# Performance work log

Hardware: AMD Instinct MI355X
Metric: run time of the kernel (lower is better)

## Reference

```python
import math
import jax, jax.numpy as jnp
from jax import lax

D_MODEL = 2048
BATCH = 2
SEQ = 4096
DEPTH = 4

N_EVEN = (DEPTH + 1) // 2
N_ODD = DEPTH // 2

S5_WIDTH = D_MODEL // 2
RWKV_WIDTH = D_MODEL - S5_WIDTH
S5_GROUP = 16
S5_GROUPS = S5_WIDTH // S5_GROUP
S5_STATE = 64
S5_DT_MIN = 0.001
S5_DT_MAX = 0.1
RWKV_HEAD = 64
RWKV_HEADS = RWKV_WIDTH // RWKV_HEAD
RWKV_W_RANK = 64
RWKV_A_RANK = 64
RWKV_G_RANK = 160
EVEN_IN = S5_WIDTH + 3 * RWKV_WIDTH + RWKV_W_RANK + RWKV_A_RANK + RWKV_G_RANK
SHIFT_COLS = EVEN_IN - S5_WIDTH
GN_EPS = 64e-5

LRU_WIDTH = D_MODEL
LRU_BLOCKS = 8
LRU_BLOCK = LRU_WIDTH // LRU_BLOCKS
CONV_WIDTH = 4
LRU_C = 8.0

D_FF = -(-8 * D_MODEL // (3 * 256)) * 256
NORM_EPS = 1e-6


def rms_norm(x, g):
    xf = x.astype(jnp.float32)
    y = xf * lax.rsqrt(jnp.mean(xf * xf, axis=-1, keepdims=True) + NORM_EPS)
    return (y * g.astype(jnp.float32)).astype(x.dtype)


def token_shift(z):
    return jnp.pad(z, ((0, 0), (1, 0), (0, 0)))[:, :-1]


def complex_linear_combine(e1, e2):
    a1r, a1i, b1r, b1i = e1
    a2r, a2i, b2r, b2i = e2
    ar = a1r * a2r - a1i * a2i
    ai = a1r * a2i + a1i * a2r
    br = a2r * b1r - a2i * b1i + b2r
    bi = a2r * b1i + a2i * b1r + b2i
    return ar, ai, br, bi


def real_linear_combine(e1, e2):
    a1, b1 = e1
    a2, b2 = e2
    return a1 * a2, a2 * b1 + b2


def s5_mixer(u, lam_re, lam_im, log_dt, b_re, b_im, c_re, c_im, d_skip, w_glu):
    f32 = jnp.float32
    bsz, t_len, _ = u.shape
    uf = u.astype(f32).reshape(bsz, t_len, S5_GROUPS, S5_GROUP)
    dt = jnp.exp(log_dt.astype(f32))[:, None]
    lr = lam_re.astype(f32)
    li = lam_im.astype(f32)
    mag = jnp.exp(lr * dt)
    abar_re = mag * jnp.cos(li * dt)
    abar_im = mag * jnp.sin(li * dt)
    den = lr * lr + li * li
    nr = abar_re - 1.0
    ni = abar_im
    gam_re = (nr * lr + ni * li) / den
    gam_im = (ni * lr - nr * li) / den
    br_ = b_re.astype(f32)
    bi_ = b_im.astype(f32)
    bb_re = gam_re[..., None] * br_ - gam_im[..., None] * bi_
    bb_im = gam_re[..., None] * bi_ + gam_im[..., None] * br_
    bu_re = jnp.einsum('btgc,gpc->tbgp', uf, bb_re)
    bu_im = jnp.einsum('btgc,gpc->tbgp', uf, bb_im)
    a_re = jnp.broadcast_to(abar_re, (t_len, 1, S5_GROUPS, S5_STATE))
    a_im = jnp.broadcast_to(abar_im, (t_len, 1, S5_GROUPS, S5_STATE))
    _, _, s_re, s_im = lax.associative_scan(
        complex_linear_combine, (a_re, a_im, bu_re, bu_im), axis=0)
    y = (jnp.einsum('tbgp,gcp->btgc', s_re, c_re.astype(f32))
         - jnp.einsum('tbgp,gcp->btgc', s_im, c_im.astype(f32)))
    y = y + d_skip.astype(f32).reshape(S5_GROUPS, S5_GROUP) * uf
    y = jax.nn.gelu(y.reshape(bsz, t_len, S5_WIDTH)).astype(u.dtype)
    return y * jax.nn.sigmoid(y @ w_glu)


def rwkv7_mixer(r, k, v, w_lr, a_lr, g_lr, w0, w2, a0, a2, g2, k_k, k_a, r_k,
                lnx_w, lnx_b):
    f32 = jnp.float32
    bsz, t_len, _ = r.shape
    r, k, v = r.astype(f32), k.astype(f32), v.astype(f32)
    w = -jax.nn.softplus(-(w0.astype(f32) + jnp.tanh(w_lr.astype(f32)) @ w2.astype(f32))) - 0.5
    decay = jnp.exp(-jnp.exp(w))
    a = jax.nn.sigmoid(a0.astype(f32) + a_lr.astype(f32) @ a2.astype(f32))
    g = jax.nn.sigmoid(g_lr.astype(f32)) @ g2.astype(f32)
    hs = (bsz, t_len, RWKV_HEADS, RWKV_HEAD)
    kk = (k * k_k.astype(f32)).reshape(hs)
    kk = kk * lax.rsqrt(jnp.maximum(jnp.sum(kk * kk, -1, keepdims=True), 1e-24))
    k = k * (1.0 + (a - 1.0) * k_a.astype(f32))
    rh, kh, vh = r.reshape(hs), k.reshape(hs), v.reshape(hs)
    ah = a.reshape(hs)
    wh = decay.reshape(hs)
    vec_a = -kk
    vec_b = kk * ah
    tf = lambda z: jnp.swapaxes(z, 0, 1)

    def step(state, inp):
        r_t, w_t, k_t, v_t, a_t, b_t = inp
        sa = jnp.einsum('bhvk,bhk->bhv', state, a_t)
        state = (state * w_t[:, :, None, :]
                 + sa[..., None] * b_t[:, :, None, :]
                 + v_t[..., None] * k_t[:, :, None, :])
        return state, jnp.einsum('bhvk,bhk->bhv', state, r_t)

    s0 = jnp.zeros((bsz, RWKV_HEADS, RWKV_HEAD, RWKV_HEAD), f32)
    _, y = lax.scan(step, s0, (tf(rh), tf(wh), tf(kh), tf(vh), tf(vec_a), tf(vec_b)))
    y = tf(y)
    mu = jnp.mean(y, -1, keepdims=True)
    var = jnp.mean(jnp.square(y - mu), -1, keepdims=True)
    y = (y - mu) * lax.rsqrt(var + GN_EPS)
    y = y * lnx_w.astype(f32).reshape(RWKV_HEADS, RWKV_HEAD) + lnx_b.astype(f32).reshape(RWKV_HEADS, RWKV_HEAD)
    bonus = jnp.sum(rh * kh * r_k.astype(f32), -1, keepdims=True) * vh
    y = (y + bonus).reshape(bsz, t_len, RWKV_WIDTH)
    return y * g


def even_mixer(h, w_in, shift_mu, s5_lam_re, s5_lam_im, s5_log_dt, s5_b_re, s5_b_im,
               s5_c_re, s5_c_im, s5_d, s5_w_glu, rw_w0, rw_w2, rw_a0, rw_a2, rw_g2,
               rw_k_k, rw_k_a, rw_r_k, rw_lnx_w, rw_lnx_b, w_out):
    p = h @ w_in
    u = p[..., :S5_WIDTH]
    z = p[..., S5_WIDTH:]
    z = z + (token_shift(z) - z) * shift_mu
    o = 0
    r = z[..., o:o + RWKV_WIDTH]; o += RWKV_WIDTH
    k = z[..., o:o + RWKV_WIDTH]; o += RWKV_WIDTH
    v = z[..., o:o + RWKV_WIDTH]; o += RWKV_WIDTH
    w_lr = z[..., o:o + RWKV_W_RANK]; o += RWKV_W_RANK
    a_lr = z[..., o:o + RWKV_A_RANK]; o += RWKV_A_RANK
    g_lr = z[..., o:o + RWKV_G_RANK]
    y_s5 = s5_mixer(u, s5_lam_re, s5_lam_im, s5_log_dt, s5_b_re, s5_b_im,
                    s5_c_re, s5_c_im, s5_d, s5_w_glu)
    y_rw = rwkv7_mixer(r, k, v, w_lr, a_lr, g_lr, rw_w0, rw_w2, rw_a0, rw_a2, rw_g2,
                       rw_k_k, rw_k_a, rw_r_k, rw_lnx_w, rw_lnx_b)
    y = jnp.concatenate([y_s5, y_rw.astype(h.dtype)], axis=-1)
    return y @ w_out


def odd_mixer(h, w_in, conv_w, conv_b, w_r, b_r, w_i, b_i, lam, w_out):
    f32 = jnp.float32
    bsz, t_len, _ = h.shape
    p = h @ w_in
    gate = jax.nn.gelu(p[..., :LRU_WIDTH])
    xb = p[..., LRU_WIDTH:]
    xc = lax.conv_general_dilated(
        xb, conv_w.astype(xb.dtype)[:, None, :], window_strides=(1,),
        padding=[(CONV_WIDTH - 1, 0)], dimension_numbers=('NWC', 'WIO', 'NWC'),
        feature_group_count=LRU_WIDTH) + conv_b
    xf = xc.astype(f32)
    xblk = xf.reshape(bsz, t_len, LRU_BLOCKS, LRU_BLOCK)
    gr = (jnp.einsum('btnc,ncd->btnd', xblk, w_r.astype(f32)).reshape(bsz, t_len, LRU_WIDTH)
          + b_r.astype(f32))
    gi = (jnp.einsum('btnc,ncd->btnd', xblk, w_i.astype(f32)).reshape(bsz, t_len, LRU_WIDTH)
          + b_i.astype(f32))
    log_a = -LRU_C * jax.nn.sigmoid(gr) * jax.nn.softplus(-lam.astype(f32))
    a = jnp.exp(log_a)
    mult = jnp.sqrt(-jnp.expm1(2.0 * log_a))
    bx = mult * jax.nn.sigmoid(gi) * xf
    _, hseq = lax.associative_scan(real_linear_combine, (a, bx), axis=1)
    return (hseq.astype(h.dtype) * gate) @ w_out


def swiglu(h, w_gate, w_up, w_down):
    return (jax.nn.silu(h @ w_gate) * (h @ w_up)) @ w_down


def setup_inputs(seed: int = 0) -> dict:
    key = jax.random.key(seed)
    ks = iter(jax.random.split(key, 48))
    nrm = lambda shape, s: jax.random.normal(next(ks), shape, jnp.float32) * s
    uni = lambda shape, lo, hi: jax.random.uniform(next(ks), shape, jnp.float32, lo, hi)
    E, O = N_EVEN, N_ODD
    G, P, C = S5_GROUPS, S5_STATE, S5_GROUP
    a8 = uni((O, LRU_WIDTH), 0.9, 0.999)
    a_base = a8 ** (1.0 / LRU_C)
    return {
        "x": nrm((BATCH, SEQ, D_MODEL), 1.0),
        "ev_w_in": nrm((E, D_MODEL, EVEN_IN), D_MODEL ** -0.5),
        "ev_shift_mu": uni((E, SHIFT_COLS), 0.0, 1.0),
        "s5_lam_re": -0.5 + nrm((E, G, P), 0.01),
        "s5_lam_im": math.pi * jnp.arange(P, dtype=jnp.float32) + nrm((E, G, P), 0.01),
        "s5_log_dt": uni((E, G), math.log(S5_DT_MIN), math.log(S5_DT_MAX)),
        "s5_b_re": nrm((E, G, P, C), (2.0 * C) ** -0.5),
        "s5_b_im": nrm((E, G, P, C), (2.0 * C) ** -0.5),
        "s5_c_re": nrm((E, G, C, P), (2.0 * P) ** -0.5),
        "s5_c_im": nrm((E, G, C, P), (2.0 * P) ** -0.5),
        "s5_d": nrm((E, S5_WIDTH), 1.0),
        "s5_w_glu": nrm((E, S5_WIDTH, S5_WIDTH), S5_WIDTH ** -0.5),
        "rw_w0": uni((E, RWKV_WIDTH), -5.0, 1.0),
        "rw_w2": nrm((E, RWKV_W_RANK, RWKV_WIDTH), 0.1),
        "rw_a0": nrm((E, RWKV_WIDTH), 0.1),
        "rw_a2": nrm((E, RWKV_A_RANK, RWKV_WIDTH), 0.5 * RWKV_A_RANK ** -0.5),
        "rw_g2": nrm((E, RWKV_G_RANK, RWKV_WIDTH), RWKV_G_RANK ** -0.5),
        "rw_k_k": 0.85 + nrm((E, RWKV_WIDTH), 0.02),
        "rw_k_a": 1.0 + nrm((E, RWKV_WIDTH), 0.02),
        "rw_r_k": nrm((E, RWKV_HEADS, RWKV_HEAD), 0.1),
        "rw_lnx_w": 1.0 + nrm((E, RWKV_WIDTH), 0.02),
        "rw_lnx_b": nrm((E, RWKV_WIDTH), 0.01),
        "ev_w_out": nrm((E, D_MODEL, D_MODEL), D_MODEL ** -0.5),
        "od_w_in": nrm((O, D_MODEL, 2 * LRU_WIDTH), D_MODEL ** -0.5),
        "od_conv_w": nrm((O, CONV_WIDTH, LRU_WIDTH), CONV_WIDTH ** -0.5),
        "od_conv_b": nrm((O, LRU_WIDTH), 0.01),
        "lru_w_r": nrm((O, LRU_BLOCKS, LRU_BLOCK, LRU_BLOCK), LRU_BLOCK ** -0.5),
        "lru_b_r": nrm((O, LRU_WIDTH), 0.01),
        "lru_w_i": nrm((O, LRU_BLOCKS, LRU_BLOCK, LRU_BLOCK), LRU_BLOCK ** -0.5),
        "lru_b_i": nrm((O, LRU_WIDTH), 0.01),
        "lru_lam": jnp.log(a_base) - jnp.log1p(-a_base),
        "od_w_out": nrm((O, LRU_WIDTH, D_MODEL), LRU_WIDTH ** -0.5),
        "ffn_w_gate": nrm((DEPTH, D_MODEL, D_FF), D_MODEL ** -0.5),
        "ffn_w_up": nrm((DEPTH, D_MODEL, D_FF), D_MODEL ** -0.5),
        "ffn_w_down": nrm((DEPTH, D_FF, D_MODEL), D_FF ** -0.5),
        "norm_mix_pre": 1.0 + nrm((DEPTH, D_MODEL), 0.02),
        "norm_mix_post": 1.0 + nrm((DEPTH, D_MODEL), 0.02),
        "norm_ffn_pre": 1.0 + nrm((DEPTH, D_MODEL), 0.02),
        "norm_ffn_post": 1.0 + nrm((DEPTH, D_MODEL), 0.02),
    }


def reference(x, ev_w_in, ev_shift_mu, s5_lam_re, s5_lam_im, s5_log_dt, s5_b_re, s5_b_im,
              s5_c_re, s5_c_im, s5_d, s5_w_glu, rw_w0, rw_w2, rw_a0, rw_a2, rw_g2,
              rw_k_k, rw_k_a, rw_r_k, rw_lnx_w, rw_lnx_b, ev_w_out,
# ... rest of the reference not shown
```

## Files before the change

kernel.hip:

```cpp
#include <hip/hip_runtime.h>
#include <hip/hip_cooperative_groups.h>
#include <cstdio>
namespace cg = cooperative_groups;

#define LAS __attribute__((address_space(3)))
typedef unsigned short bf16_t;
typedef short bf16x8 __attribute__((ext_vector_type(8)));
typedef float f32x4 __attribute__((ext_vector_type(4)));
typedef unsigned u32x4 __attribute__((ext_vector_type(4)));
typedef unsigned u32x2 __attribute__((ext_vector_type(2)));

constexpr int MTOK = 8192, TSEQ = 4096, DM = 2048, DFF = 5632;
constexpr int EVIN_N = 4384, EVIN_NP = 4608, LRK = 384;
constexpr int NTHREADS = 512, NWAVES = 8;
constexpr int BM = 256, BK = 64, HALF = 128, HTB = HALF * BK * 2, STAGE_BYTES = 8 * HTB, NXCD = 8, WGM = 8;
constexpr int LDS_BYTES = STAGE_BYTES;

constexpr size_t al256(size_t x) { return (x + 255) & ~(size_t)255; }
constexpr size_t SZ_EVIN = (size_t)EVIN_NP * DM * 2, SZ_GLU = (size_t)1024 * 1024 * 2, SZ_LR = (size_t)3072 * LRK * 2, SZ_SQ = (size_t)DM * DM * 2;
constexpr size_t SZ_ODIN = (size_t)4096 * DM * 2, SZ_GATES = (size_t)4096 * 256 * 2, SZ_GU = (size_t)2 * DFF * DM * 2, SZ_DN = (size_t)DM * DFF * 2;
constexpr size_t WS_EVIN = 0;
constexpr size_t WS_GLU = WS_EVIN + 2 * SZ_EVIN;
constexpr size_t WS_LR = WS_GLU + 2 * SZ_GLU;
constexpr size_t WS_EVOUT = WS_LR + 2 * SZ_LR;
constexpr size_t WS_ODIN = WS_EVOUT + 2 * SZ_SQ;
constexpr size_t WS_GATES = WS_ODIN + 2 * SZ_ODIN;
constexpr size_t WS_ODOUT = WS_GATES + 2 * SZ_GATES;
constexpr size_t WS_GU = WS_ODOUT + 2 * SZ_SQ;
constexpr size_t WS_DN = WS_GU + 4 * SZ_GU;
constexpr size_t WS_H = WS_DN + 4 * SZ_DN;
constexpr size_t WS_P = WS_H + (size_t)MTOK * DM * 2;
constexpr size_t WS_YMIX = WS_P + (size_t)MTOK * EVIN_NP * 2;
constexpr size_t WS_ACT = WS_YMIX + (size_t)MTOK * DM * 4;
constexpr size_t WS_MIX2 = WS_ACT + (size_t)MTOK * DFF * 2;
constexpr size_t WS_END = WS_MIX2 + (size_t)MTOK * DM * 4;
constexpr size_t WS_LRACT = WS_ACT;
constexpr size_t WS_DEC = WS_LRACT + (size_t)MTOK * LRK * 2;
constexpr size_t WS_AB = WS_DEC + (size_t)MTOK * 1024 * 4;
constexpr size_t WS_GB = WS_AB + (size_t)MTOK * 1024 * 2;
constexpr size_t WS_Y5 = WS_GB + (size_t)MTOK * 1024 * 2;
static_assert(WS_Y5 + (size_t)MTOK * 1024 * 2 <= WS_MIX2, "even temporaries overflow ACT");
constexpr size_t WS_YRAW = WS_MIX2;
constexpr size_t WS_YCAT = WS_MIX2 + (size_t)MTOK * 1024 * 4;
constexpr size_t WS_GATE = WS_P;
constexpr size_t WS_XB = WS_P + (size_t)MTOK * DM * 2;
constexpr size_t WS_XC = WS_YMIX;
constexpr size_t WS_AA = WS_ACT;
constexpr size_t WS_BX = WS_MIX2;

struct Params { const float* in[39]; float* out; unsigned char* ws; };

__device__ __forceinline__ unsigned cvt_pk_bf16(float lo, float hi) { unsigned r; asm volatile("v_cvt_pk_bf16_f32 %0, %1, %2" : "=v"(r) : "v"(lo), "v"(hi)); return r; }
__device__ __forceinline__ float bflo(unsigned w) { return __uint_as_float(w << 16); }
__device__ __forceinline__ float bfhi(unsigned w) { return __uint_as_float(w & 0xffff0000u); }
__device__ __forceinline__ float sigm(float x) { return __builtin_amdgcn_rcpf(1.0f + __expf(-x)); }
__device__ __forceinline__ float gelu_t(float x) { return x * sigm(1.5957691216057308f * (x + 0.044715f * x * x * x)); }
__device__ __forceinline__ float softplus_f(float z) { return fmaxf(z, 0.f) + __logf(1.0f + __expf(-fabsf(z))); }
__device__ __forceinline__ void unpack8(const u32x4 w, float (&f)[8]) {
    f[0] = bflo(w.x); f[1] = bfhi(w.x); f[2] = bflo(w.y); f[3] = bfhi(w.y); f[4] = bflo(w.z); f[5] = bfhi(w.z); f[6] = bflo(w.w); f[7] = bfhi(w.w);
}
__device__ __forceinline__ u32x4 pack8(const float (&f)[8]) { u32x4 w; w.x = cvt_pk_bf16(f[0], f[1]); w.y = cvt_pk_bf16(f[2], f[3]); w.z = cvt_pk_bf16(f[4], f[5]); w.w = cvt_pk_bf16(f[6], f[7]); return w; }
__device__ __forceinline__ float wave_sum(float v) {
#pragma unroll
    for (int o = 1; o < 64; o <<= 1) v += __shfl_xor(v, o);
    return v;
}
template <int CTRL> __device__ __forceinline__ float dpp_f(float x) { return __int_as_float(__builtin_amdgcn_update_dpp(0, __float_as_int(x), CTRL, 0xf, 0xf, true)); }
__device__ __forceinline__ float row16_sum(float x) {
    x += dpp_f<0xB1>(x);
    x += dpp_f<0x4E>(x);
    x += dpp_f<0x141>(x);
    x += dpp_f<0x140>(x);
    return x;
}
#define LDS_WAIT() asm volatile("s_waitcnt lgkmcnt(0)" ::: "memory")

__device__ __forceinline__ int lds_byte(int r, int c) { const int st = (r >> 4) * 2 + (c >> 5), rr = r & 15, cc = c & 31, ob = rr * 64 + cc * 2; return st * 1024 + (ob ^ (((ob >> 9) & 1) << 5)); }
__device__ __forceinline__ void stage_rc(int b, int& R, int& C) { const int st = b / 1024, sb = b % 1024, swz = sb ^ (((sb >> 9) & 1) << 5); R = (st >> 1) * 16 + swz / 64; C = (st & 1) * 32 + (swz % 64) / 2; }
__device__ __forceinline__ int perm32(int rho) { const int n = rho >> 4, i = rho & 15; return 8 * (i >> 2) + 4 * n + (i & 3); }

struct Unit { int pm, pn; };
struct Gemm { const bf16_t* A; const bf16_t* Bt; int lda, K, apn_shift, apn_mul; };
struct StaticOrder {
    int nM, nN, nwg, G, c;
    __device__ void init(int M, int N, int G_, int c_) { nM = M / BM; nN = N / BM; nwg = nM * nN; G = G_; c = c_; }
    __device__ bool next(int i, Unit& u) const {
        const long L = (long)i * G + c; if (L >= nwg) return false;
        int wgid = (int)L; { const int q = nwg / NXCD, r = nwg % NXCD, xcd = wgid % NXCD, off = wgid / NXCD; wgid = (xcd < r ? xcd * (q + 1) : r * (q + 1) + (xcd - r) * q) + off; }
        const int nig = WGM * nN, gid = wgid / nig, fm = gid * WGM, gsz = (nM - fm) < WGM ? (nM - fm) : WGM;
        u.pm = fm + ((wgid % nig) % gsz); u.pn = (wgid % nig) / gsz; return true;
    }
};

struct EpiF32 {
    static constexpr bool PERM = false;
    float* C; int ldc;
    __device__ __forceinline__ void operator()(const f32x4 (&acc)[2][2][4][2], const Unit& u, int wr, int wc, int fr, int fq) const {
        const int row0 = u.pm * BM + wr * 64 + fr, col0 = u.pn * BM + wc * 32 + 4 * fq;
#pragma unroll
        for (int ai = 0; ai < 2; ++ai)
#pragma unroll
            for (int m = 0; m < 4; ++m) { float* rowp = C + (size_t)(row0 + ai * HALF + m * 16) * ldc + col0;
#pragma unroll
                for (int bj = 0; bj < 2; ++bj)
#pragma unroll
                    for (int n = 0; n < 2; ++n) *(f32x4*)(rowp + bj * HALF + n * 16) = acc[ai][bj][m][n]; }
    }
};
struct EpiBf16 {
    static constexpr bool PERM = true;
    bf16_t* O; int ldc;
    __device__ __forceinline__ void operator()(const f32x4 (&acc)[2][2][4][2], const Unit& u, int wr, int wc, int fr, int fq) const {
        const int row0 = u.pm * BM + wr * 64 + fr, col0 = u.pn * BM + wc * 32 + 8 * fq;
#pragma unroll
        for (int ai = 0; ai < 2; ++ai)
#pragma unroll
            for (int m = 0; m < 4; ++m) { bf16_t* rowp = O + (size_t)(row0 + ai * HALF + m * 16) * ldc + col0;
#pragma unroll
                for (int bj = 0; bj < 2; ++bj) { const f32x4 v0 = acc[ai][bj][m][0], v1 = acc[ai][bj][m][1];
                    u32x4 w; w.x = cvt_pk_bf16(v0[0], v0[1]); w.y = cvt_pk_bf16(v0[2], v0[3]); w.z = cvt_pk_bf16(v1[0], v1[1]); w.w = cvt_pk_bf16(v1[2], v1[3]);
                    *(u32x4*)(rowp + bj * HALF) = w; } }
    }
};
struct EpiOddIn {
    static constexpr bool PERM = true;
    bf16_t* GATE; bf16_t* XB;
    __device__ __forceinline__ void operator()(const f32x4 (&acc)[2][2][4][2], const Unit& u, int wr, int wc, int fr, int fq) const {
        const bool isg = u.pn < 8; bf16_t* base = isg ? GATE : XB;
        const int row0 = u.pm * BM + wr * 64 + fr, col0 = (u.pn & 7) * BM + wc * 32 + 8 * fq;
#pragma unroll
        for (int ai = 0; ai < 2; ++ai)
#pragma unroll
            for (int m = 0; m < 4; ++m) { bf16_t* rowp = base + (size_t)(row0 + ai * HALF + m * 16) * DM + col0;
#pragma unroll
                for (int bj = 0; bj < 2; ++bj) { f32x4 v0 = acc[ai][bj][m][0], v1 = acc[ai][bj][m][1];
                    if (isg) {
#pragma unroll
                        for (int j = 0; j < 4; ++j) { v0[j] = gelu_t(v0[j]); v1[j] = gelu_t(v1[j]); } }
                    u32x4 w; w.x = cvt_pk_bf16(v0[0], v0[1]); w.y = cvt_pk_bf16(v0[2], v0[3]); w.z = cvt_pk_bf16(v1[0], v1[1]); w.w = cvt_pk_bf16(v1[2], v1[3]);
                    *(u32x4*)(rowp + bj * HALF) = w; } }
    }
};
struct EpiLR {
    static constexpr bool PERM = true;
    float* DEC; bf16_t* AB; bf16_t* GB; const float* w0; const float* a0;
    __device__ __forceinline__ void operator()(const f32x4 (&acc)[2][2][4][2], const Unit& u, int wr, int wc, int fr, int fq) const {
        const int type = u.pn >> 2;
        bf16_t* obase = AB; if (type == 2) obase = GB;
        const int row0 = u.pm * BM + wr * 64 + fr, col0 = (u.pn & 3) * BM + wc * 32 + 8 * fq;
#pragma unroll
        for (int bj = 0; bj < 2; ++bj) {
            const int col = col0 + bj * HALF;
            f32x4 c0 = (f32x4){0.f, 0.f, 0.f, 0.f}, c1 = c0;
            if (type == 0) { c0 = *(const f32x4*)(w0 + col); c1 = *(const f32x4*)(w0 + col + 4); }
            else if (type == 1) { c0 = *(const f32x4*)(a0 + col); c1 = *(const f32x4*)(a0 + col + 4); }
#pragma unroll
            for (int ai = 0; ai < 2; ++ai)
#pragma unroll
                for (int m = 0; m < 4; ++m) {
                    const size_t off = (size_t)(row0 + ai * HALF + m * 16) * 1024 + col;
                    f32x4 v0 = acc[ai][bj][m][0] + c0, v1 = acc[ai][bj][m][1] + c1;
                    if (type == 0) {
#pragma unroll
                        for (int j = 0; j < 4; ++j) { v0[j] = __expf(-__expf(-softplus_f(-v0[j]) - 0.5f)); v1[j] = __expf(-__expf(-softplus_f(-v1[j]) - 0.5f)); }
                        *(f32x4*)(DEC + off) = v0; *(f32x4*)(DEC + off + 4) = v1;
                    } else {
                        if (type == 1) {
#pragma unroll
                            for (int j = 0; j < 4; ++j) { v0[j] = sigm(v0[j]); v1[j] = sigm(v1[j]); } }
                        u32x4 w; w.x = cvt_pk_bf16(v0[0], v0[1]); w.y = cvt_pk_bf16(v0[2], v0[3]); w.z = cvt_pk_bf16(v1[0], v1[1]); w.w = cvt_pk_bf16(v1[2], v1[3]);
                        *(u32x4*)(obase + off) = w;
                    }
                }
        }
    }
};
struct EpiGLU {
    static constexpr bool PERM = true;
    const bf16_t* Y5; bf16_t* YCAT;
    __device__ __forceinline__ void operator()(const f32x4 (&acc)[2][2][4][2], const Unit& u, int wr, int wc, int fr, int fq) const {
        const int row0 = u.pm * BM + wr * 64 + fr, col0 = u.pn * BM + wc * 32 + 8 * fq;
#pragma unroll
        for (int ai = 0; ai < 2; ++ai)
#pragma unroll
            for (int m = 0; m < 4; ++m) { const int row = row0 + ai * HALF + m * 16;
#pragma unroll
                for (int bj = 0; bj < 2; ++bj) { const f32x4 v0 = acc[ai][bj][m][0], v1 = acc[ai][bj][m][1];
                    const u32x4 yw = *(const u32x4*)(Y5 + (size_t)row * 1024 + col0 + bj * HALF);
// ... 282 lines not shown
        const int m = it >> 7, hc = (it & 127) * 8;
        const bf16_t* pr = P + (size_t)m * EVIN_NP + 1024 + hc; const bool hp = (m & (TSEQ - 1)) != 0;
        const u32x4 z4 = (u32x4){0u, 0u, 0u, 0u};
        const u32x4 rc = *(const u32x4*)pr, kc = *(const u32x4*)(pr + 1024), vc = *(const u32x4*)(pr + 2048);
        const u32x4 rp = hp ? *(const u32x4*)(pr - EVIN_NP) : z4, kp = hp ? *(const u32x4*)(pr - EVIN_NP + 1024) : z4, vp = hp ? *(const u32x4*)(pr - EVIN_NP + 2048) : z4;
        const u32x4 aw = *(const u32x4*)(AB + (size_t)m * 1024 + hc), gw_ = *(const u32x4*)(GB + (size_t)m * 1024 + hc);
        const f32x4 y0 = *(const f32x4*)(YRAW + (size_t)m * 1024 + hc), y1 = *(const f32x4*)(YRAW + (size_t)m * 1024 + hc + 4);
        float r[8], k[8], v[8], a[8], gg[8], t8[8], y[8];
        unpack8(rc, r); unpack8(rp, t8);
#pragma unroll
        for (int j = 0; j < 8; ++j) r[j] = r[j] + (t8[j] - r[j]) * mu[hc + j];
        unpack8(kc, k); unpack8(kp, t8);
#pragma unroll
        for (int j = 0; j < 8; ++j) k[j] = k[j] + (t8[j] - k[j]) * mu[1024 + hc + j];
        unpack8(vc, v); unpack8(vp, t8);
#pragma unroll
        for (int j = 0; j < 8; ++j) v[j] = v[j] + (t8[j] - v[j]) * mu[2048 + hc + j];
        unpack8(aw, a); unpack8(gw_, gg);
#pragma unroll
        for (int j = 0; j < 4; ++j) { y[j] = y0[j]; y[4 + j] = y1[j]; }
        float s = 0.f, bo = 0.f;
#pragma unroll
        for (int j = 0; j < 8; ++j) { s += y[j]; const float kx = k[j] * (1.0f + (a[j] - 1.0f) * k_a[hc + j]); bo += r[j] * kx * r_k[hc + j]; }
        s += __shfl_xor(s, 1); s += __shfl_xor(s, 2); s += __shfl_xor(s, 4);
        bo += __shfl_xor(bo, 1); bo += __shfl_xor(bo, 2); bo += __shfl_xor(bo, 4);
        const float mean = s * (1.0f / 64.0f);
        float q = 0.f;
#pragma unroll
        for (int j = 0; j < 8; ++j) { y[j] -= mean; q += y[j] * y[j]; }
        q += __shfl_xor(q, 1); q += __shfl_xor(q, 2); q += __shfl_xor(q, 4);
        const float rstd = rsqrtf(q * (1.0f / 64.0f) + 64e-5f);
        float o[8];
#pragma unroll
        for (int j = 0; j < 8; ++j) o[j] = (y[j] * rstd * lnw[hc + j] + lnb[hc + j] + bo * v[j]) * gg[j];
        *(u32x4*)(YCAT + (size_t)m * DM + 1024 + hc) = pack8(o);
    }
}

__device__ __forceinline__ void s5_scan(LAS unsigned char* ldsb, int pair, const bf16_t* P, bf16_t* Y5, const float* lam_re, const float* lam_im, const float* log_dt,
                                        const float* b_re, const float* b_im, const float* c_re, const float* c_im, const float* dsk, int tid) {
    const int lane = tid & 63, wid = __builtin_amdgcn_readfirstlane(tid >> 6), fr = lane & 15, fq = lane >> 4;
    const int b = pair >> 6, g = pair & 63;
    LAS float* BR = (LAS float*)ldsb;
    LAS float* BI = BR + 64 * 68;
    LAS bf16_t* SR = (LAS bf16_t*)(BI + 64 * 68);
    LAS bf16_t* SI = SR + 64 * 72;
    const float dt = __expf(log_dt[g]);
    const int tt = wid & 3, ri = wid >> 2;
    bf16x8 bfrag[4];
#pragma unroll
    for (int pt = 0; pt < 4; ++pt) {
        const int p = pt * 16 + fr;
        const float lr = lam_re[g * 64 + p], li = lam_im[g * 64 + p];
        const float mag = __expf(lr * dt), ang = li * dt;
        const float are = mag * cosf(ang), aim = mag * sinf(ang);
        const float den = lr * lr + li * li, nr = are - 1.0f, ni = aim;
        const float gre = (nr * lr + ni * li) / den, gim = (ni * lr - nr * li) / den;
        float o[8];
#pragma unroll
        for (int e = 0; e < 8; ++e) {
            float val = 0.f;
            if (fq < 2) { const float br = b_re[(size_t)(g * 64 + p) * 16 + fq * 8 + e], bi = b_im[(size_t)(g * 64 + p) * 16 + fq * 8 + e];
                val = ri ? (gre * bi + gim * br) : (gre * br - gim * bi); }
            o[e] = val;
        }
        const u32x4 w = pack8(o); bfrag[pt] = __builtin_bit_cast(bf16x8, w);
    }
    float are_, aim_;
    { const float lr = lam_re[g * 64 + lane], li = lam_im[g * 64 + lane]; const float mag = __expf(lr * dt), ang = li * dt; are_ = mag * cosf(ang); aim_ = mag * sinf(ang); }
    bf16x8 cfrag[4];
#pragma unroll
    for (int kk = 0; kk < 4; ++kk) {
        float o[8];
#pragma unroll
        for (int e = 0; e < 8; ++e) { const int p = (kk & 1) * 32 + fq * 8 + e; o[e] = (kk < 2) ? c_re[(size_t)(g * 16 + fr) * 64 + p] : -c_im[(size_t)(g * 16 + fr) * 64 + p]; }
        const u32x4 w = pack8(o); cfrag[kk] = __builtin_bit_cast(bf16x8, w);
    }
    const f32x4 d4 = *(const f32x4*)(dsk + g * 16 + fq * 4);
    float sre = 0.f, sim = 0.f;
    const size_t m0 = (size_t)b * TSEQ;
    const u32x4 z4 = (u32x4){0u, 0u, 0u, 0u};
    u32x4 ucur = (fq < 2) ? *(const u32x4*)(P + (m0 + tt * 16 + fr) * EVIN_NP + g * 16 + fq * 8) : z4;
    for (int ch = 0; ch < TSEQ / 64; ++ch) {
        const size_t mc = m0 + (size_t)ch * 64;
        u32x4 unext = z4;
        if (ch + 1 < TSEQ / 64 && fq < 2) unext = *(const u32x4*)(P + (mc + 64 + tt * 16 + fr) * EVIN_NP + g * 16 + fq * 8);
        u32x2 usk = (u32x2){0u, 0u};
        if (wid < 4) usk = *(const u32x2*)(P + (mc + wid * 16 + fr) * EVIN_NP + g * 16 + fq * 4);
        {
            const bf16x8 ufrag = __builtin_bit_cast(bf16x8, ucur);
            LAS float* dst = (ri ? BI : BR) + (tt * 16 + fq * 4) * 68 + fr;
#pragma unroll
            for (int pt = 0; pt < 4; ++pt) {
                f32x4 d = (f32x4){0.f, 0.f, 0.f, 0.f};
                d = __builtin_amdgcn_mfma_f32_16x16x32_bf16(ufrag, bfrag[pt], d, 0, 0, 0);
#pragma unroll
                for (int jj = 0; jj < 4; ++jj) dst[jj * 68 + pt * 16] = d[jj];
            }
        }
        __syncthreads();
        if (wid == 0) {
#pragma unroll
            for (int t8 = 0; t8 < 8; ++t8) {
                float xr[8], xi[8];
#pragma unroll
                for (int i = 0; i < 8; ++i) { xr[i] = BR[(t8 * 8 + i) * 68 + lane]; xi[i] = BI[(t8 * 8 + i) * 68 + lane]; }
#pragma unroll
                for (int i = 0; i < 8; ++i) {
                    const float nre = are_ * sre - aim_ * sim + xr[i], nim = are_ * sim + aim_ * sre + xi[i];
                    sre = nre; sim = nim;
                    const unsigned w = cvt_pk_bf16(sre, sim);
                    SR[(t8 * 8 + i) * 72 + lane] = (bf16_t)(w & 0xffffu); SI[(t8 * 8 + i) * 72 + lane] = (bf16_t)(w >> 16);
                }
            }
        }
        __syncthreads();
        if (wid < 4) {
            f32x4 d = (f32x4){0.f, 0.f, 0.f, 0.f};
#pragma unroll
            for (int kk = 0; kk < 4; ++kk) {
                const LAS bf16_t* src = ((kk < 2) ? SR : SI) + (wid * 16 + fr) * 72 + (kk & 1) * 32 + fq * 8;
                const bf16x8 sfrag = *(const LAS bf16x8*)src;
                d = __builtin_amdgcn_mfma_f32_16x16x32_bf16(cfrag[kk], sfrag, d, 0, 0, 0);
            }
            const float u0 = bflo(usk.x), u1 = bfhi(usk.x), u2 = bflo(usk.y), u3 = bfhi(usk.y);
            const float y0 = gelu_t(d[0] + d4[0] * u0), y1 = gelu_t(d[1] + d4[1] * u1), y2 = gelu_t(d[2] + d4[2] * u2), y3 = gelu_t(d[3] + d4[3] * u3);
            u32x2 w; w.x = cvt_pk_bf16(y0, y1); w.y = cvt_pk_bf16(y2, y3);
            *(u32x2*)(Y5 + (mc + wid * 16 + fr) * 1024 + g * 16 + fq * 4) = w;
        }
        ucur = unext;
    }
}

__device__ __forceinline__ void lru_scan(LAS unsigned char* ldsb, int wi, const float* AA, const float* BX, const bf16_t* GATE, bf16_t* HG, int tid) {
    const int c = tid & 31, seg = tid >> 5;
    const int b = wi >> 6, ch = (wi & 63) * 32 + c;
    LAS float* SA = (LAS float*)ldsb; LAS float* SH = SA + 512;
    const size_t base = ((size_t)b * TSEQ + (size_t)seg * 256) * DM + ch;
    float Ap = 1.f, h = 0.f;
#pragma unroll 8
    for (int t = 0; t < 256; ++t) { const float a = AA[base + (size_t)t * DM], x = BX[base + (size_t)t * DM]; h = a * h + x; Ap *= a; }
    SA[seg * 32 + c] = Ap; SH[seg * 32 + c] = h;
    __syncthreads();
    float hin = 0.f;
    for (int s = 0; s < seg; ++s) hin = SA[s * 32 + c] * hin + SH[s * 32 + c];
    h = hin;
#pragma unroll 8
    for (int t = 0; t < 256; ++t) { const float a = AA[base + (size_t)t * DM], x = BX[base + (size_t)t * DM]; h = a * h + x;
        const float gt = __uint_as_float((unsigned)GATE[base + (size_t)t * DM] << 16);
        HG[base + (size_t)t * DM] = (bf16_t)(cvt_pk_bf16(h * gt, 0.f) & 0xffffu); }
    __syncthreads();
}

typedef __attribute__((address_space(4))) const Params CParams;
#define KP() ({ CParams* q_ = pp; asm volatile("" : "+s"(q_)); q_; })
#define PIN(i) (KP()->in[i])
#define ws (KP()->ws)
#define XRES (KP()->out)
#define H ((bf16_t*)(ws + WS_H))
#define P ((bf16_t*)(ws + WS_P))
#define YMIX ((float*)(ws + WS_YMIX))
#define ACT ((bf16_t*)(ws + WS_ACT))
#define tid ({ int t_ = wave_s * 64 + (int)__builtin_amdgcn_mbcnt_hi(~0u, __builtin_amdgcn_mbcnt_lo(~0u, 0u)); asm volatile("" : "+v"(t_)); t_; })
#define lane (tid & 63)
#define wid (__builtin_amdgcn_readfirstlane(tid >> 6))
#define gw (bid * NWAVES + wid)
#define gt (bid * NTHREADS + tid)

template <int layer>
__device__ __forceinline__ void layer_body(CParams* pp, const int wave_s, LAS unsigned char* lds, cg::grid_group& grid) {
    const int G = gridDim.x, bid = blockIdx.x;
    const int NGW = G * NWAVES, NGT = G * NTHREADS;
        const int li = layer >> 1;
        if ((layer & 1) == 0) {
            const float* mu = PIN(2) + (size_t)li * 3360;
            { Gemm g{H, (const bf16_t*)(ws + WS_EVIN + li * SZ_EVIN), DM, DM, 0, 0}; StaticOrder S; S.init(MTOK, EVIN_NP, G, bid);
              EpiBf16 E{P, EVIN_NP}; gemm_phase<EpiBf16>(lds, g, S, E, tid); }
            grid.sync();
            {
                bf16_t* LRA = (bf16_t*)(ws + WS_LRACT);
                for (int i = gt; i < MTOK * LRK; i += NGT) {
                    const int m = i / LRK, j = i % LRK; float v = 0.f;
                    if (j < 288) { const int col = 4096 + j; const float z = __uint_as_float((unsigned)P[(size_t)m * EVIN_NP + col] << 16);
                        const float zp = (m & (TSEQ - 1)) ? __uint_as_float((unsigned)P[(size_t)(m - 1) * EVIN_NP + col] << 16) : 0.f;
                        const float zz = z + (zp - z) * mu[col - 1024];
                        v = (j < 64) ? (2.0f * sigm(2.0f * zz) - 1.0f) : ((j < 128) ? zz : sigm(zz)); }
                    LRA[i] = (bf16_t)(cvt_pk_bf16(v, 0.f) & 0xffffu);
                }
            }
            grid.sync();
            { Gemm g{(const bf16_t*)(ws + WS_LRACT), (const bf16_t*)(ws + WS_LR + li * SZ_LR), LRK, LRK, 0, 0}; StaticOrder S; S.init(MTOK, 3072, G, bid);
              EpiLR E{(float*)(ws + WS_DEC), (bf16_t*)(ws + WS_AB), (bf16_t*)(ws + WS_GB), PIN(12) + li * 1024, PIN(14) + li * 1024}; gemm_phase<EpiLR>(lds, g, S, E, tid); }
            grid.sync();
            for (int wi = bid; wi < 256; wi += G) {
                if (wi < 128) rwkv_scan(lds, wi, P, (const float*)(ws + WS_DEC), (const bf16_t*)(ws + WS_AB), (float*)(ws + WS_YRAW), mu, PIN(17) + li * 1024, PIN(18) + li * 1024, tid);
                else s5_scan(lds, wi - 128, P, (bf16_t*)(ws + WS_Y5), PIN(3) + li * 4096, PIN(4) + li * 4096, PIN(5) + li * 64,
                             PIN(6) + (size_t)li * 65536, PIN(7) + (size_t)li * 65536, PIN(8) + (size_t)li * 65536, PIN(9) + (size_t)li * 65536, PIN(10) + li * 1024, tid);
                __syncthreads();
            }
            grid.sync();
            {
                Gemm g{(const bf16_t*)(ws + WS_Y5), (const bf16_t*)(ws + WS_GLU + li * SZ_GLU), 1024, 1024, 0, 0}; StaticOrder S; S.init(MTOK, 1024, G, bid);
                EpiGLU E{(const bf16_t*)(ws + WS_Y5), (bf16_t*)(ws + WS_YCAT)}; gemm_phase<EpiGLU>(lds, g, S, E, tid);
                if (bid >= 128 || G < 256) {
                    const int nb = (G < 256) ? G : (G - 128), b0 = (G < 256) ? bid : (bid - 128);
                    rwkv_post(b0 * NTHREADS + tid, nb * NTHREADS, (const float*)(ws + WS_YRAW), P, (const bf16_t*)(ws + WS_AB), (const bf16_t*)(ws + WS_GB), (bf16_t*)(ws + WS_YCAT),
                              mu, PIN(18) + li * 1024, PIN(19) + li * 1024, PIN(20) + li * 1024, PIN(21) + li * 1024);
                }
            }
            grid.sync();
            { Gemm g{(const bf16_t*)(ws + WS_YCAT), (const bf16_t*)(ws + WS_EVOUT + li * SZ_SQ), DM, DM, 0, 0}; StaticOrder S; S.init(MTOK, DM, G, bid);
              EpiF32 E{YMIX, DM}; gemm_phase<EpiF32>(lds, g, S, E, tid); }
            grid.sync();
        } else {
            bf16_t* GATE = (bf16_t*)(ws + WS_GATE); bf16_t* XB = (bf16_t*)(ws + WS_XB); bf16_t* XC = (bf16_t*)(ws + WS_XC);
            { Gemm g{H, (const bf16_t*)(ws + WS_ODIN + li * SZ_ODIN), DM, DM, 0, 0}; StaticOrder S; S.init(MTOK, 4096, G, bid);
              EpiOddIn E{GATE, XB}; gemm_phase<EpiOddIn>(lds, g, S, E, tid); }
            grid.sync();
            {
                const float* cw = PIN(24) + (size_t)li * 4 * DM; const float* cb = PIN(25) + (size_t)li * DM;
                for (int i = gt; i < MTOK * (DM / 8); i += NGT) {
                    const int m = i >> 8, c8 = (i & 255) * 8, t = m & (TSEQ - 1);
                    float acc[8];
#pragma unroll
                    for (int j = 0; j < 8; ++j) acc[j] = cb[c8 + j];
#pragma unroll
                    for (int q = 0; q < 4; ++q) {
                        if (t - 3 + q >= 0) { const u32x4 xw = *(const u32x4*)(XB + (size_t)(m - 3 + q) * DM + c8); float xv[8]; unpack8(xw, xv);
#pragma unroll
                            for (int j = 0; j < 8; ++j) acc[j] += cw[q * DM + c8 + j] * xv[j]; }
                    }
                    *(u32x4*)(XC + (size_t)m * DM + c8) = pack8(acc);
                }
            }
            grid.sync();
            { Gemm g{XC, (const bf16_t*)(ws + WS_GATES + li * SZ_GATES), DM, 256, 1, 256}; StaticOrder S; S.init(MTOK, 4096, G, bid);
              EpiGates E{XC, (float*)(ws + WS_AA), (float*)(ws + WS_BX), PIN(27) + li * DM, PIN(29) + li * DM, PIN(30) + li * DM}; gemm_phase<EpiGates>(lds, g, S, E, tid); }
            grid.sync();
            for (int wi = bid; wi < 128; wi += G) lru_scan(lds, wi, (const float*)(ws + WS_AA), (const float*)(ws + WS_BX), GATE, XB  , tid);
            grid.sync();
            { Gemm g{XB  , (const bf16_t*)(ws + WS_ODOUT + li * SZ_SQ), DM, DM, 0, 0}; StaticOrder S; S.init(MTOK, DM, G, bid);
              EpiF32 E{YMIX, DM}; gemm_phase<EpiF32>(lds, g, S, E, tid); }
            grid.sync();
        }
        norm_rows(YMIX, XRES, XRES, PIN(36) + layer * DM, PIN(37) + layer * DM, H, gw, NGW, lane);
        grid.sync();
        { Gemm g{H, (const bf16_t*)(ws + WS_GU + layer * SZ_GU), DM, DM, 0, 0}; StaticOrder S; S.init(MTOK, 2 * DFF, G, bid);
          EpiGU E{ACT}; gemm_phase<EpiGU>(lds, g, S, E, tid); }
        grid.sync();
        { Gemm g{ACT, (const bf16_t*)(ws + WS_DN + layer * SZ_DN), DFF, DFF, 0, 0}; StaticOrder S; S.init(MTOK, DM, G, bid);
          EpiF32 E{YMIX, DM}; gemm_phase<EpiF32>(lds, g, S, E, tid); }
        grid.sync();
        norm_rows(YMIX, XRES, XRES, PIN(38) + layer * DM, (layer < 3) ? (PIN(35) + (layer + 1) * DM) : nullptr, H, gw, NGW, lane);
        if (layer < 3) grid.sync();
}

__global__ void __launch_bounds__(NTHREADS) mega_fwd(Params p) {
    extern __shared__ __attribute__((aligned(16))) unsigned char lds_raw[];
    LAS unsigned char* lds = (LAS unsigned char*)lds_raw;
    cg::grid_group grid = cg::this_grid();
    CParams* pp = (CParams*)__builtin_amdgcn_kernarg_segment_ptr();
    const int wave_s = __builtin_amdgcn_readfirstlane(threadIdx.x >> 6);
    const int G = gridDim.x, bid = blockIdx.x;
    const int NGW = G * NWAVES, NGT = G * NTHREADS;

    {
        LAS float* scr = (LAS float*)(lds + wid * 8448);
        for (int e = 0; e < 2; ++e) {
            bf16_t* wevin = (bf16_t*)(ws + WS_EVIN + e * SZ_EVIN);
            TR_JOB(PIN(1) + (size_t)e * DM * EVIN_N, EVIN_N, DM, EVIN_N, wevin, DM, nl);
            for (int i = gt; i < (EVIN_NP - EVIN_N) * DM / 8; i += NGT) *(u32x4*)(wevin + (size_t)EVIN_N * DM + (size_t)i * 8) = (u32x4){0u, 0u, 0u, 0u};
            TR_JOB(PIN(11) + (size_t)e * 1024 * 1024, 1024, 1024, 1024, (bf16_t*)(ws + WS_GLU + e * SZ_GLU), 1024, nl);
            TR_JOB(PIN(22) + (size_t)e * DM * DM, DM, DM, DM, (bf16_t*)(ws + WS_EVOUT + e * SZ_SQ), DM, nl);
            {
                bf16_t* wlr = (bf16_t*)(ws + WS_LR + e * SZ_LR);
                const float* w2 = PIN(13) + (size_t)e * 64 * 1024; const float* a2 = PIN(15) + (size_t)e * 64 * 1024; const float* g2 = PIN(16) + (size_t)e * 160 * 1024;
                for (int i = gt; i < 3072 * (LRK / 8); i += NGT) {
                    const int n = i / (LRK / 8), k8 = (i % (LRK / 8)) * 8, type = n >> 10, nn = n & 1023;
                    float o[8];
#pragma unroll
                    for (int j = 0; j < 8; ++j) { const int k = k8 + j; float v = 0.f;
                        if (type == 0) { if (k < 64) v = w2[(size_t)k * 1024 + nn]; }
                        else if (type == 1) { if (k >= 64 && k < 128) v = a2[(size_t)(k - 64) * 1024 + nn]; }
                        else { if (k >= 128 && k < 288) v = g2[(size_t)(k - 128) * 1024 + nn]; }
                        o[j] = v; }
                    *(u32x4*)(wlr + (size_t)n * LRK + k8) = pack8(o);
                }
            }
        }
        for (int o = 0; o < 2; ++o) {
            TR_JOB(PIN(23) + (size_t)o * DM * 4096, 4096, DM, 4096, (bf16_t*)(ws + WS_ODIN + o * SZ_ODIN), DM, nl);
            TR_JOB(PIN(31) + (size_t)o * DM * DM, DM, DM, DM, (bf16_t*)(ws + WS_ODOUT + o * SZ_SQ), DM, nl);
            bf16_t* wg = (bf16_t*)(ws + WS_GATES + o * SZ_GATES);
            for (int it = gw; it < 16 * 32; it += NGW) {
                const int job = it >> 5, sub = it & 31, blk = job >> 1, ri = job & 1, kb = sub >> 3, nl = (sub & 7) * 32;
                const float* W = (ri ? PIN(28) : PIN(26)) + (size_t)(o * 8 + blk) * 65536;
                tr_item(W, 256, kb * 64, nl, wg, 256, (2 * blk + (nl >> 7)) * 256 + ri * 128 + (nl & 127), kb * 64, scr, lane);
            }
        }
        for (int l = 0; l < 4; ++l) {
            bf16_t* wgu = (bf16_t*)(ws + WS_GU + l * SZ_GU);
            TR_JOB(PIN(32) + (size_t)l * DM * DFF, DFF, DM, DFF, wgu, DM, (nl >> 7) * 256 + (nl & 127));
            TR_JOB(PIN(33) + (size_t)l * DM * DFF, DFF, DM, DFF, wgu, DM, (nl >> 7) * 256 + 128 + (nl & 127));
            TR_JOB(PIN(34) + (size_t)l * DFF * DM, DM, DFF, DM, (bf16_t*)(ws + WS_DN + l * SZ_DN), DFF, nl);
        }
        norm_rows(nullptr, PIN(0), XRES, nullptr, PIN(35), H, gw, NGW, lane);
    }
    grid.sync();

    layer_body<0>(pp, wave_s, lds, grid);
    layer_body<1>(pp, wave_s, lds, grid);
    layer_body<2>(pp, wave_s, lds, grid);
    layer_body<3>(pp, wave_s, lds, grid);
}

#undef KP
#undef PIN
#undef ws
#undef XRES
#undef H
#undef P
#undef YMIX
#undef ACT
#undef tid
#undef lane
#undef wid
#undef gw
#undef gt

extern "C" void kernel_launch(void* const* d_in, const int* in_sizes, int n_in, void* d_out, int out_size, void* d_ws, size_t ws_size, hipStream_t stream) {
    static int grid = 0;
    if (grid == 0) {
        if (n_in != 39 || out_size != MTOK * DM || ws_size < WS_END) { fprintf(stderr, "kernel_launch: unexpected shapes (n_in %d out %d ws %zu need %zu)\n", n_in, out_size, ws_size, (size_t)WS_END); grid = -1; return; }
        int dev = 0, cus = 0, per_cu = 0;
        (void)hipGetDevice(&dev);
        (void)hipDeviceGetAttribute(&cus, hipDeviceAttributeMultiprocessorCount, dev);
        if (hipFuncSetAttribute((const void*)mega_fwd, hipFuncAttributeMaxDynamicSharedMemorySize, LDS_BYTES) != hipSuccess) { fprintf(stderr, "kernel_launch: hipFuncSetAttribute failed\n"); grid = -1; return; }
        if (hipOccupancyMaxActiveBlocksPerMultiprocessor(&per_cu, (const void*)mega_fwd, NTHREADS, LDS_BYTES) != hipSuccess || per_cu < 1) { fprintf(stderr, "kernel_launch: occupancy query gave %d\n", per_cu); per_cu = 1; }
        (void)hipGetLastError();
        grid = cus * 1;
    }
    if (grid < 0) return;
    Params p{};
    for (int i = 0; i < 39; ++i) p.in[i] = (const float*)d_in[i];
    p.out = (float*)d_out; p.ws = (unsigned char*)d_ws;
    void* args[] = {&p};
    hipError_t e = hipLaunchCooperativeKernel((const void*)mega_fwd, dim3(grid), dim3(NTHREADS), args, LDS_BYTES, stream);
    if (e != hipSuccess) fprintf(stderr, "cooperative launch failed: %s (grid %d)\n", hipGetErrorString(e), grid);
}
```

Before: 5.809 ms.

## Replace cooperative grid.sync with hierarchical per-XCD atomic barrier

Replaces the cooperative-groups grid sync between the phases of each layer with a custom two-level barrier. Blocks first gather on a per-XCD counter, then one representative per XCD arrives at a top-level counter, so fewer blocks contend on a single global atomic. Adds a barrier region in the workspace that is memset before every launch, a small LDS state slot, and spin loops with a timeout escape. A timeout would silently skip synchronisation, and the memset adds a launch.

```diff
diff --git a/kernel.hip b/kernel.hip
--- a/kernel.hip
+++ b/kernel.hip
@@ -14,7 +14,7 @@
 constexpr int EVIN_N = 4384, EVIN_NP = 4608, LRK = 384;
 constexpr int NTHREADS = 512, NWAVES = 8;
 constexpr int BM = 256, BK = 64, HALF = 128, HTB = HALF * BK * 2, STAGE_BYTES = 8 * HTB, NXCD = 8, WGM = 8;
-constexpr int LDS_BYTES = STAGE_BYTES;
+constexpr int LDS_BYTES = STAGE_BYTES + 64;
 
 constexpr size_t al256(size_t x) { return (x + 255) & ~(size_t)255; }
 constexpr size_t SZ_EVIN = (size_t)EVIN_NP * DM * 2, SZ_GLU = (size_t)1024 * 1024 * 2, SZ_LR = (size_t)3072 * LRK * 2, SZ_SQ = (size_t)DM * DM * 2;
@@ -33,7 +33,8 @@
 constexpr size_t WS_YMIX = WS_P + (size_t)MTOK * EVIN_NP * 2;
 constexpr size_t WS_ACT = WS_YMIX + (size_t)MTOK * DM * 4;
 constexpr size_t WS_MIX2 = WS_ACT + (size_t)MTOK * DFF * 2;
-constexpr size_t WS_END = WS_MIX2 + (size_t)MTOK * DM * 4;
+constexpr size_t WS_BAR = WS_MIX2 + (size_t)MTOK * DM * 4;
+constexpr size_t WS_END = WS_BAR + 16384;
 constexpr size_t WS_LRACT = WS_ACT;
 constexpr size_t WS_DEC = WS_LRACT + (size_t)MTOK * LRK * 2;
 constexpr size_t WS_AB = WS_DEC + (size_t)MTOK * 1024 * 4;
@@ -622,6 +623,62 @@
     __syncthreads();
 }
 
+#define XB_TMO      128
+#define XB_XCNT(j)  (256  + 64 * (j))
+#define XB_XSUB(j)  (1280 + 64 * (j))
+#define XB_XGEN(j)  (2304 + 64 * (j))
+#define XB_TOP      3328
+#define XB_TOPGEN   3392
+#define XCD_BAR_WORDS 3456
+#define XB_SPIN_CAP (1u << 18)
+__device__ __forceinline__ unsigned xb_ld(unsigned* p)              { return __hip_atomic_load(p, __ATOMIC_RELAXED, __HIP_MEMORY_SCOPE_AGENT); }
+__device__ __forceinline__ unsigned xb_add(unsigned* p, unsigned v) { return __hip_atomic_fetch_add(p, v, __ATOMIC_RELAXED, __HIP_MEMORY_SCOPE_AGENT); }
+__device__ __forceinline__ unsigned xb_xcc_id() { return (unsigned)__builtin_amdgcn_s_getreg((3 << 11) | 20) & 0xFu; }
+#define XB_SPIN(cond, bar) do { unsigned _sp = 0; while (cond) { __builtin_amdgcn_s_sleep(1); \
+    if ((++_sp & 255u) == 0u) { if (xb_ld(&(bar)[XB_TMO])) break; if (_sp > XB_SPIN_CAP) { atomicAdd(&(bar)[XB_TMO], 1u); break; } } } } while (0)
+struct XcdBarrier { unsigned* bar; unsigned x; volatile LAS unsigned* st; };
+__device__ __forceinline__ void xcd_barrier_complete(unsigned* bar, unsigned x, unsigned& nloc, unsigned& nx) {
+    const unsigned G = gridDim.x * gridDim.y * gridDim.z;
+    unsigned sum, cnt, mine, sp = 0u;
+    for (;;) {
+        sum = 0u; cnt = 0u; mine = 0u;
+#pragma unroll
+        for (unsigned j = 0; j < 16; ++j) { const unsigned c = xb_ld(&bar[XB_XCNT(j)]); sum += c; cnt += (c > 0u) ? 1u : 0u; mine = (j == x) ? c : mine; }
+        if (sum == G) break;
+        __builtin_amdgcn_s_sleep(1);
+        if ((++sp & 255u) == 0u) { if (xb_ld(&bar[XB_TMO])) break; if (sp > XB_SPIN_CAP) { atomicAdd(&bar[XB_TMO], 1u); break; } }
+    }
+    nloc = mine > 0u ? mine : 1u; nx = cnt > 0u ? cnt : 1u;
+}
+__device__ __forceinline__ void xcd_barrier(const XcdBarrier& b, int tid_) {
+    asm volatile("s_waitcnt vmcnt(0)" ::: "memory");
+    __syncthreads();
+    if (tid_ == 0) {
+        unsigned* bar = b.bar;
+        __builtin_amdgcn_s_waitcnt(0);
+        unsigned nloc = b.st[0], nx = b.st[1];
+        if (nloc == 0u) { xcd_barrier_complete(bar, b.x, nloc, nx); b.st[0] = nloc; b.st[1] = nx; }
+        const unsigned old = xb_add(&bar[XB_XSUB(b.x)], 1u);
+        const unsigned gen = old / nloc;
+        if (old + 1u == (gen + 1u) * nloc) {
+            __builtin_amdgcn_fence(__ATOMIC_RELEASE, "agent");
+            asm volatile("s_waitcnt vmcnt(0)" ::: "memory");
+            const unsigned og = xb_add(&bar[XB_TOP], 1u);
+            const unsigned tg = og / nx;
+            if (og + 1u == (tg + 1u) * nx) xb_add(&bar[XB_TOPGEN], 1u);
+            else XB_SPIN(xb_ld(&bar[XB_TOPGEN]) == tg, bar);
+            __builtin_amdgcn_fence(__ATOMIC_ACQUIRE, "agent");
+            xb_add(&bar[XB_XGEN(b.x)], 1u);
+            asm volatile("s_waitcnt vmcnt(0)" ::: "memory");
+        } else {
+            XB_SPIN(xb_ld(&bar[XB_XGEN(b.x)]) == gen, bar);
+            __builtin_amdgcn_fence(__ATOMIC_ACQUIRE, "agent");
+            asm volatile("s_waitcnt vmcnt(0)" ::: "memory");
+        }
+    }
+    __syncthreads();
+}
+
 typedef __attribute__((address_space(4))) const Params CParams;
 #define KP() ({ CParams* q_ = pp; asm volatile("" : "+s"(q_)); q_; })
 #define PIN(i) (KP()->in[i])
@@ -636,9 +693,10 @@
 #define wid (__builtin_amdgcn_readfirstlane(tid >> 6))
 #define gw (bid * NWAVES + wid)
 #define gt (bid * NTHREADS + tid)
+#define GBAR() do { XcdBarrier xb_; xb_.bar = (unsigned*)(ws + WS_BAR); xb_.x = xcc; xb_.st = (volatile LAS unsigned*)(lds + STAGE_BYTES); xcd_barrier(xb_, tid); } while (0)
 
 template <int layer>
-__device__ __forceinline__ void layer_body(CParams* pp, const int wave_s, LAS unsigned char* lds, cg::grid_group& grid) {
+__device__ __forceinline__ void layer_body(CParams* pp, const int wave_s, LAS unsigned char* lds, const unsigned xcc) {
     const int G = gridDim.x, bid = blockIdx.x;
     const int NGW = G * NWAVES, NGT = G * NTHREADS;
         const int li = layer >> 1;
@@ -646,7 +704,7 @@
             const float* mu = PIN(2) + (size_t)li * 3360;
             { Gemm g{H, (const bf16_t*)(ws + WS_EVIN + li * SZ_EVIN), DM, DM, 0, 0}; StaticOrder S; S.init(MTOK, EVIN_NP, G, bid);
               EpiBf16 E{P, EVIN_NP}; gemm_phase<EpiBf16>(lds, g, S, E, tid); }
-            grid.sync();
+            GBAR();
             {
                 bf16_t* LRA = (bf16_t*)(ws + WS_LRACT);
                 for (int i = gt; i < MTOK * LRK; i += NGT) {
@@ -658,17 +716,17 @@
                     LRA[i] = (bf16_t)(cvt_pk_bf16(v, 0.f) & 0xffffu);
                 }
             }
-            grid.sync();
+            GBAR();
             { Gemm g{(const bf16_t*)(ws + WS_LRACT), (const bf16_t*)(ws + WS_LR + li * SZ_LR), LRK, LRK, 0, 0}; StaticOrder S; S.init(MTOK, 3072, G, bid);
               EpiLR E{(float*)(ws + WS_DEC), (bf16_t*)(ws + WS_AB), (bf16_t*)(ws + WS_GB), PIN(12) + li * 1024, PIN(14) + li * 1024}; gemm_phase<EpiLR>(lds, g, S, E, tid); }
-            grid.sync();
+            GBAR();
             for (int wi = bid; wi < 256; wi += G) {
                 if (wi < 128) rwkv_scan(lds, wi, P, (const float*)(ws + WS_DEC), (const bf16_t*)(ws + WS_AB), (float*)(ws + WS_YRAW), mu, PIN(17) + li * 1024, PIN(18) + li * 1024, tid);
                 else s5_scan(lds, wi - 128, P, (bf16_t*)(ws + WS_Y5), PIN(3) + li * 4096, PIN(4) + li * 4096, PIN(5) + li * 64,
                              PIN(6) + (size_t)li * 65536, PIN(7) + (size_t)li * 65536, PIN(8) + (size_t)li * 65536, PIN(9) + (size_t)li * 65536, PIN(10) + li * 1024, tid);
                 __syncthreads();
             }
-            grid.sync();
+            GBAR();
             {
                 Gemm g{(const bf16_t*)(ws + WS_Y5), (const bf16_t*)(ws + WS_GLU + li * SZ_GLU), 1024, 1024, 0, 0}; StaticOrder S; S.init(MTOK, 1024, G, bid);
                 EpiGLU E{(const bf16_t*)(ws + WS_Y5), (bf16_t*)(ws + WS_YCAT)}; gemm_phase<EpiGLU>(lds, g, S, E, tid);
@@ -678,15 +736,15 @@
                               mu, PIN(18) + li * 1024, PIN(19) + li * 1024, PIN(20) + li * 1024, PIN(21) + li * 1024);
                 }
             }
-            grid.sync();
+            GBAR();
             { Gemm g{(const bf16_t*)(ws + WS_YCAT), (const bf16_t*)(ws + WS_EVOUT + li * SZ_SQ), DM, DM, 0, 0}; StaticOrder S; S.init(MTOK, DM, G, bid);
               EpiF32 E{YMIX, DM}; gemm_phase<EpiF32>(lds, g, S, E, tid); }
-            grid.sync();
+            GBAR();
         } else {
             bf16_t* GATE = (bf16_t*)(ws + WS_GATE); bf16_t* XB = (bf16_t*)(ws + WS_XB); bf16_t* XC = (bf16_t*)(ws + WS_XC);
             { Gemm g{H, (const bf16_t*)(ws + WS_ODIN + li * SZ_ODIN), DM, DM, 0, 0}; StaticOrder S; S.init(MTOK, 4096, G, bid);
               EpiOddIn E{GATE, XB}; gemm_phase<EpiOddIn>(lds, g, S, E, tid); }
-            grid.sync();
+            GBAR();
             {
                 const float* cw = PIN(24) + (size_t)li * 4 * DM; const float* cb = PIN(25) + (size_t)li * DM;
                 for (int i = gt; i < MTOK * (DM / 8); i += NGT) {
@@ -703,33 +761,37 @@
                     *(u32x4*)(XC + (size_t)m * DM + c8) = pack8(acc);
                 }
             }
-            grid.sync();
+            GBAR();
             { Gemm g{XC, (const bf16_t*)(ws + WS_GATES + li * SZ_GATES), DM, 256, 1, 256}; StaticOrder S; S.init(MTOK, 4096, G, bid);
               EpiGates E{XC, (float*)(ws + WS_AA), (float*)(ws + WS_BX), PIN(27) + li * DM, PIN(29) + li * DM, PIN(30) + li * DM}; gemm_phase<EpiGates>(lds, g, S, E, tid); }
-            grid.sync();
+            GBAR();
             for (int wi = bid; wi < 128; wi += G) lru_scan(lds, wi, (const float*)(ws + WS_AA), (const float*)(ws + WS_BX), GATE, XB  , tid);
-            grid.sync();
+            GBAR();
             { Gemm g{XB  , (const bf16_t*)(ws + WS_ODOUT + li * SZ_SQ), DM, DM, 0, 0}; StaticOrder S; S.init(MTOK, DM, G, bid);
               EpiF32 E{YMIX, DM}; gemm_phase<EpiF32>(lds, g, S, E, tid); }
-            grid.sync();
+            GBAR();
         }
         norm_rows(YMIX, XRES, XRES, PIN(36) + layer * DM, PIN(37) + layer * DM, H, gw, NGW, lane);
-        grid.sync();
+        GBAR();
         { Gemm g{H, (const bf16_t*)(ws + WS_GU + layer * SZ_GU), DM, DM, 0, 0}; StaticOrder S; S.init(MTOK, 2 * DFF, G, bid);
           EpiGU E{ACT}; gemm_phase<EpiGU>(lds, g, S, E, tid); }
-        grid.sync();
+        GBAR();
         { Gemm g{ACT, (const bf16_t*)(ws + WS_DN + layer * SZ_DN), DFF, DFF, 0, 0}; StaticOrder S; S.init(MTOK, DM, G, bid);
           EpiF32 E{YMIX, DM}; gemm_phase<EpiF32>(lds, g, S, E, tid); }
-        grid.sync();
+        GBAR();
         norm_rows(YMIX, XRES, XRES, PIN(38) + layer * DM, (layer < 3) ? (PIN(35) + (layer + 1) * DM) : nullptr, H, gw, NGW, lane);
-        if (layer < 3) grid.sync();
+        if (layer < 3) GBAR();
 }
 
 __global__ void __launch_bounds__(NTHREADS) mega_fwd(Params p) {
     extern __shared__ __attribute__((aligned(16))) unsigned char lds_raw[];
     LAS unsigned char* lds = (LAS unsigned char*)lds_raw;
     cg::grid_group grid = cg::this_grid();
+    if (threadIdx.x < 16) ((LAS unsigned*)(lds + STAGE_BYTES))[threadIdx.x] = 0u;
+    __syncthreads();
+    const unsigned xcc = xb_xcc_id();
     CParams* pp = (CParams*)__builtin_amdgcn_kernarg_segment_ptr();
+    if (threadIdx.x == 0) (void)xb_add(&((unsigned*)(ws + WS_BAR))[XB_XCNT(xcc)], 1u);
     const int wave_s = __builtin_amdgcn_readfirstlane(threadIdx.x >> 6);
     const int G = gridDim.x, bid = blockIdx.x;
     const int NGW = G * NWAVES, NGT = G * NTHREADS;
@@ -778,10 +840,10 @@
     }
     grid.sync();
 
-    layer_body<0>(pp, wave_s, lds, grid);
-    layer_body<1>(pp, wave_s, lds, grid);
-    layer_body<2>(pp, wave_s, lds, grid);
-    layer_body<3>(pp, wave_s, lds, grid);
+    layer_body<0>(pp, wave_s, lds, xcc);
+    layer_body<1>(pp, wave_s, lds, xcc);
+    layer_body<2>(pp, wave_s, lds, xcc);
+    layer_body<3>(pp, wave_s, lds, xcc);
 }
 
 #undef KP
@@ -797,6 +859,7 @@
 #undef wid
 #undef gw
 #undef gt
+#undef GBAR
 
 extern "C" void kernel_launch(void* const* d_in, const int* in_sizes, int n_in, void* d_out, int out_size, void* d_ws, size_t ws_size, hipStream_t stream) {
     static int grid = 0;
@@ -811,6 +874,7 @@
         grid = cus * 1;
     }
     if (grid < 0) return;
+    if (hipMemsetAsync((char*)d_ws + WS_BAR, 0, 16384, stream) != hipSuccess) { fprintf(stderr, "kernel_launch: memset failed\n"); return; }
     Params p{};
     for (int i = 0; i < 39; ++i) p.in[i] = (const float*)d_in[i];
     p.out = (float*)d_out; p.ws = (unsigned char*)d_ws;
```

Measured after the change: 5.130 ms. 1.13x faster.
